# Performance work log

Hardware: AMD Instinct MI355X
Metric: run time of the kernel (lower is better)

Reference implementation:

```python
import math, functools
import jax, jax.numpy as jnp
from jax import lax

D_MODEL = 1024
BATCH = 8
SEQ = 2048
DEPTH = 4
DEC_BATCH = 128
DEC_SEQ = 8
PAST_LEN = 8192

HEAD_DIM = 64
ATTN_W = D_MODEL // 2
N_Q_HEADS = ATTN_W // HEAD_DIM
N_KV_HEADS = N_Q_HEADS // 4
Q_GROUP = N_Q_HEADS // N_KV_HEADS
KV_W = N_KV_HEADS * HEAD_DIM
WINDOW = 128
BLOCK = 128
ROT_DIM = HEAD_DIM // 4
ROPE_THETA = 500000.0
SSM_W = D_MODEL - ATTN_W
SSM_GROUP_CH = 16
N_SSM_GROUPS = SSM_W // SSM_GROUP_CH
SSM_STATE = 64
DT_MIN = 1e-3
DT_MAX = 1e-1
MIX_W = ATTN_W + SSM_W
IN_W = ATTN_W + 2 * KV_W + ATTN_W + 2 * SSM_W
SPLIT_IDX = (ATTN_W, ATTN_W + KV_W, ATTN_W + 2 * KV_W, 2 * ATTN_W + 2 * KV_W,
             2 * ATTN_W + 2 * KV_W + SSM_W)
EPS = 1e-6
NEG_INF = -1e30


def rms_norm(x, g):
    xf = x.astype(jnp.float32)
    y = xf * lax.rsqrt(jnp.mean(xf * xf, axis=-1, keepdims=True) + EPS)
    return (y * g.astype(jnp.float32)).astype(x.dtype)


def rope_partial(x, pos):
    half = ROT_DIM // 2
    inv = ROPE_THETA ** (-jnp.arange(half, dtype=jnp.float32) / half)
    ang = pos.astype(jnp.float32)[:, None] * inv[None, :]
    cos = jnp.cos(ang)[:, None, :].astype(x.dtype)
    sin = jnp.sin(ang)[:, None, :].astype(x.dtype)
    x1 = x[..., :half]
    x2 = x[..., half:ROT_DIM]
    return jnp.concatenate([x1 * cos - x2 * sin, x2 * cos + x1 * sin, x[..., ROT_DIM:]], axis=-1)


def sink_attention(q, k, v, mask, sinks):
    s = jnp.einsum('...qhgd,...khd->...hgqk', q, k).astype(jnp.float32) * (HEAD_DIM ** -0.5)
    s = jnp.where(mask, s, NEG_INF)
    sink = sinks.astype(jnp.float32).reshape(N_KV_HEADS, Q_GROUP)[:, :, None, None]
    m = jnp.maximum(jnp.max(s, axis=-1, keepdims=True), sink)
    p = jnp.exp(s - m)
    p = p / (jnp.sum(p, axis=-1, keepdims=True) + jnp.exp(sink - m))
    return jnp.einsum('...hgqk,...khd->...qhgd', p.astype(v.dtype), v)


def attend_prompt(q, k, v, sinks):
    Bn, L = q.shape[0], q.shape[1]
    nb = L // BLOCK
    qb = q.reshape(Bn, nb, BLOCK, N_KV_HEADS, Q_GROUP, HEAD_DIM)
    kb = k.reshape(Bn, nb, BLOCK, N_KV_HEADS, HEAD_DIM)
    vb = v.reshape(Bn, nb, BLOCK, N_KV_HEADS, HEAD_DIM)
    kk = jnp.concatenate([jnp.concatenate([jnp.zeros_like(kb[:, :1]), kb[:, :-1]], axis=1), kb], axis=2)
    vv = jnp.concatenate([jnp.concatenate([jnp.zeros_like(vb[:, :1]), vb[:, :-1]], axis=1), vb], axis=2)
    blk = jnp.arange(nb)[:, None]
    qpos = blk * BLOCK + jnp.arange(BLOCK)[None, :]
    kpos = (blk - 1) * BLOCK + jnp.arange(2 * BLOCK)[None, :]
    diff = qpos[:, :, None] - kpos[:, None, :]
    mask = (diff >= 0) & (diff <= WINDOW) & (kpos[:, None, :] >= 0)
    out = sink_attention(qb, kk, vv, mask[:, None, None], sinks)
    return out.reshape(Bn, L, ATTN_W)


def attend_sample(buf_k, buf_v, q, k, v, sinks):
    Bn, T = q.shape[0], q.shape[1]
    w = buf_k.shape[1]
    kk = jnp.concatenate([buf_k.astype(k.dtype), k], axis=1)
    vv = jnp.concatenate([buf_v.astype(v.dtype), v], axis=1)
    qpos = PAST_LEN + jnp.arange(T)
    kpos = PAST_LEN - w + jnp.arange(w + T)
    diff = qpos[:, None] - kpos[None, :]
    mask = (diff >= 0) & (diff <= WINDOW)
    qg = q.reshape(Bn, T, N_KV_HEADS, Q_GROUP, HEAD_DIM)
    out = sink_attention(qg, kk, vv, mask, sinks)
    return out.reshape(Bn, T, ATTN_W)


def complex_scan_combine(e1, e2):
    a1r, a1i, b1r, b1i = e1
    a2r, a2i, b2r, b2i = e2
    ar = a1r * a2r - a1i * a2i
    ai = a1r * a2i + a1i * a2r
    br = a2r * b1r - a2i * b1i + b2r
    bi = a2r * b1i + a2i * b1r + b2i
    return (ar, ai, br, bi)


def s5_branch(u, h0_re, h0_im, a_re, a_im, log_dt, b_re, b_im, c_re, c_im, d, w_glu, b_glu):
    f32 = jnp.float32
    Bn, L = u.shape[0], u.shape[1]
    uf = u.astype(f32).reshape(Bn, L, N_SSM_GROUPS, SSM_GROUP_CH)
    a_re = a_re.astype(f32)
    a_im = a_im.astype(f32)
    dt = jnp.exp(log_dt.astype(f32))[:, None]
    mag = jnp.exp(a_re * dt)
    abar_re = mag * jnp.cos(a_im * dt)
    abar_im = mag * jnp.sin(a_im * dt)
    den = a_re * a_re + a_im * a_im
    nr = abar_re - 1.0
    coef_re = (nr * a_re + abar_im * a_im) / den
    coef_im = (abar_im * a_re - nr * a_im) / den
    br = b_re.astype(f32)
    bi = b_im.astype(f32)
    bb_re = coef_re[..., None] * br - coef_im[..., None] * bi
    bb_im = coef_re[..., None] * bi + coef_im[..., None] * br
    bu_re = jnp.einsum('gpc,blgc->blgp', bb_re, uf)
    bu_im = jnp.einsum('gpc,blgc->blgp', bb_im, uf)
    a_seq_re = jnp.broadcast_to(abar_re, (1, L, N_SSM_GROUPS, SSM_STATE))
    a_seq_im = jnp.broadcast_to(abar_im, (1, L, N_SSM_GROUPS, SSM_STATE))
    acum_re, acum_im, hz_re, hz_im = lax.associative_scan(
        complex_scan_combine, (a_seq_re, a_seq_im, bu_re, bu_im), axis=1)
    s_re = h0_re.astype(f32)[:, None]
    s_im = h0_im.astype(f32)[:, None]
    h_re = hz_re + acum_re * s_re - acum_im * s_im
    h_im = hz_im + acum_re * s_im + acum_im * s_re
    y = (jnp.einsum('gcp,blgp->blgc', c_re.astype(f32), h_re)
         - jnp.einsum('gcp,blgp->blgc', c_im.astype(f32), h_im)
         + d.astype(f32) * uf)
    y = jax.nn.gelu(y.reshape(Bn, L, SSM_W))
    y = y * jax.nn.sigmoid(y @ w_glu.astype(f32) + b_glu.astype(f32))
    return y.astype(u.dtype), h_re[:, -1].astype(h0_re.dtype), h_im[:, -1].astype(h0_im.dtype)


def decoder_layer(x, c, pos, attend, h0_re, h0_im, norm_g, w_ada, b_ada, w_in, sinks,
                  a_re, a_im, log_dt, b_re, b_im, c_re, c_im, d, w_glu, b_glu, w_out):
    Bn, L = x.shape[0], x.shape[1]
    mod = jax.nn.silu(c) @ w_ada + b_ada
    shift, scale, gate = jnp.split(mod[:, None, :], 3, axis=-1)
    h = rms_norm(x, norm_g) * (1.0 + scale) + shift
    proj = h @ w_in
    q, k, v, za, u, zs = jnp.split(proj, SPLIT_IDX, axis=-1)
    q = rope_partial(q.reshape(Bn, L, N_Q_HEADS, HEAD_DIM), pos)
    k = rope_partial(k.reshape(Bn, L, N_KV_HEADS, HEAD_DIM), pos)
    v = v.reshape(Bn, L, N_KV_HEADS, HEAD_DIM)
    ya = attend(q, k, v, sinks)
    ys, hT_re, hT_im = s5_branch(u, h0_re, h0_im, a_re, a_im, log_dt, b_re, b_im,
                                 c_re, c_im, d, w_glu, b_glu)
    mix = jnp.concatenate([ya * jax.nn.silu(za), ys * jax.nn.silu(zs)], axis=-1)
    x = x + gate * (mix @ w_out)
    return x, k, v, hT_re, hT_im


def setup_inputs(seed: int = 0) -> dict:
    key = jax.random.key(seed)
    ks = jax.random.split(key, 26)
    f32 = jnp.float32
    win_buf = min(WINDOW, PAST_LEN)
    nrm = lambda k, s: jax.random.normal(k, s, f32)
    return {
        "x_prompt": nrm(ks[0], (BATCH, SEQ, D_MODEL)),
        "x_sample": nrm(ks[1], (DEC_BATCH, DEC_SEQ, D_MODEL)),
        "cache_k": nrm(ks[2], (DEPTH, DEC_BATCH, win_buf, N_KV_HEADS, HEAD_DIM)),
        "cache_v": nrm(ks[3], (DEPTH, DEC_BATCH, win_buf, N_KV_HEADS, HEAD_DIM)),
        "state_ssm_re": 0.3 * nrm(ks[4], (DEPTH, DEC_BATCH, N_SSM_GROUPS, SSM_STATE)),
        "state_ssm_im": 0.3 * nrm(ks[5], (DEPTH, DEC_BATCH, N_SSM_GROUPS, SSM_STATE)),
        "c_prompt": nrm(ks[6], (BATCH, D_MODEL)),
        "c_sample": nrm(ks[7], (DEC_BATCH, D_MODEL)),
        "norm_g": 1.0 + 0.05 * nrm(ks[8], (DEPTH, D_MODEL)),
        "w_ada": 0.3 * D_MODEL ** -0.5 * nrm(ks[9], (DEPTH, D_MODEL, 3 * D_MODEL)),
        "b_ada": 0.01 * nrm(ks[10], (DEPTH, 3 * D_MODEL)),
        "w_in": D_MODEL ** -0.5 * nrm(ks[11], (DEPTH, D_MODEL, IN_W)),
        "attn_sinks": 0.5 * nrm(ks[12], (DEPTH, N_Q_HEADS)),
        "ssm_a_re": -0.5 + 0.01 * nrm(ks[13], (DEPTH, N_SSM_GROUPS, SSM_STATE)),
        "ssm_a_im": math.pi * jnp.arange(SSM_STATE, dtype=f32)
                    + 0.01 * nrm(ks[14], (DEPTH, N_SSM_GROUPS, SSM_STATE)),
        "ssm_log_dt": jax.random.uniform(ks[15], (DEPTH, N_SSM_GROUPS), f32,
                                         math.log(DT_MIN), math.log(DT_MAX)),
        "ssm_b_re": (2 * SSM_GROUP_CH) ** -0.5 * nrm(ks[16], (DEPTH, N_SSM_GROUPS, SSM_STATE, SSM_GROUP_CH)),
        "ssm_b_im": (2 * SSM_GROUP_CH) ** -0.5 * nrm(ks[17], (DEPTH, N_SSM_GROUPS, SSM_STATE, SSM_GROUP_CH)),
        "ssm_c_re": SSM_STATE ** -0.5 * nrm(ks[18], (DEPTH, N_SSM_GROUPS, SSM_GROUP_CH, SSM_STATE)),
        "ssm_c_im": SSM_STATE ** -0.5 * nrm(ks[19], (DEPTH, N_SSM_GROUPS, SSM_GROUP_CH, SSM_STATE)),
        "ssm_d": nrm(ks[20], (DEPTH, N_SSM_GROUPS, SSM_GROUP_CH)),
        "w_glu": SSM_W ** -0.5 * nrm(ks[21], (DEPTH, SSM_W, SSM_W)),
        "b_glu": 0.01 * nrm(ks[22], (DEPTH, SSM_W)),
        "w_out": MIX_W ** -0.5 * nrm(ks[23], (DEPTH, MIX_W, D_MODEL)),
        "final_g": 1.0 + 0.05 * nrm(ks[24], (D_MODEL,)),
    }


def reference(x_prompt, x_sample, cache_k, cache_v, state_ssm_re, state_ssm_im, c_prompt, c_sample,
              norm_g, w_ada, b_ada, w_in, attn_sinks, ssm_a_re, ssm_a_im, ssm_log_dt,
              ssm_b_re, ssm_b_im, ssm_c_re, ssm_c_im, ssm_d, w_glu, b_glu, w_out, final_g):
    win_buf = cache_k.shape[2]
    pos_p = jnp.arange(x_prompt.shape[1])
    pos_s = PAST_LEN + jnp.arange(x_sample.shape[1])
    zeros_state = jnp.zeros((x_prompt.shape[0], N_SSM_GROUPS, SSM_STATE), x_prompt.dtype)
    xp, xs = x_prompt, x_sample
    kp_l, vp_l, srp_l, sip_l = [], [], [], []
    ks_l, vs_l, srs_l, sis_l = [], [], [], []
    for l in range(DEPTH):
        params = (norm_g[l], w_ada[l], b_ada[l], w_in[l], attn_sinks[l], ssm_a_re[l], ssm_a_im[l],
                  ssm_log_dt[l], ssm_b_re[l], ssm_b_im[l], ssm_c_re[l], ssm_c_im[l], ssm_d[l],
                  w_glu[l], b_glu[l], w_out[l])
        xp, kp, vp, hr, hi = decoder_layer(xp, c_prompt, pos_p, attend_prompt,
                                           zeros_state, zeros_state, *params)
        kp_l.append(kp[:, -win_buf:])
        vp_l.append(vp[:, -win_buf:])
        srp_l.append(hr)
        sip_l.append(hi)
        att_s = functools.partial(attend_sample, cache_k[l], cache_v[l])
        xs, kn, vn, hr_s, hi_s = decoder_layer(xs, c_sample, pos_s, att_s,
                                               state_ssm_re[l], state_ssm_im[l], *params)
        ks_l.append(jnp.concatenate([cache_k[l].astype(kn.dtype), kn], axis=1)[:, -win_buf:])
        vs_l.append(jnp.concatenate([cache_v[l].astype(vn.dtype), vn], axis=1)[:, -win_buf:])
        srs_l.append(hr_s)
        sis_l.append(hi_s)
    y_prompt = rms_norm(xp, final_g)
    y_sample = rms_norm(xs, final_g)
    new_k_prompt = jnp.stack(kp_l)
    new_v_prompt = jnp.stack(vp_l)
    new_ssm_re_prompt = jnp.stack(srp_l)
    new_ssm_im_prompt = jnp.stack(sip_l)
    new_k_sample = jnp.stack(ks_l)
    new_v_sample = jnp.stack(vs_l)
# ... rest of the reference not shown
```

## Files before the change

kernel.hip:

```cpp
#include <hip/hip_runtime.h>
#include <hip/hip_cooperative_groups.h>
#include <cstdio>
namespace cg = cooperative_groups;


#define USE_XCC_MAP 0
#define REP_PREP 1
#define REP_MOD 1
#define REP_NORM 1
#define REP_INPROJ 1
#define REP_ATTN 1
#define REP_GLU 1
#define REP_OUT0 1
typedef unsigned short u16;
using bf16x8 = __attribute__((ext_vector_type(8))) short;
using s16x4  = __attribute__((ext_vector_type(4))) short;
using f32x4  = __attribute__((ext_vector_type(4))) float;
using f32x16 = __attribute__((ext_vector_type(16))) float;
using u32x2  = __attribute__((ext_vector_type(2))) unsigned;
using u32x4  = __attribute__((ext_vector_type(4))) unsigned;
typedef __bf16 bf16_2 __attribute__((ext_vector_type(2)));
typedef float float_2 __attribute__((ext_vector_type(2)));
#define DI __device__ __forceinline__

constexpr int D = 1024, NB = 8, SEQ = 2048, DEPTH = 4, DB = 128, DS = 8;
constexpr int NTOK_P = NB * SEQ;
constexpr int NTOK = NTOK_P + DB * DS;
constexpr int INW = 2304;
constexpr int NROWS_C = NB + DB;
constexpr int PAST = 8192;
constexpr int TCH = 16;
constexpr int NCH_P = NTOK_P / TCH;
constexpr size_t O_KP = 17825792, O_VP = 18350080, O_SRP = 18874368, O_SIP = 18939904,
                 O_KS = 19005440, O_VS = 27394048, O_SRS = 35782656, O_SIS = 36831232;

struct Params {
  const float *x_prompt, *x_sample, *cache_k, *cache_v, *st_re, *st_im, *c_prompt, *c_sample,
      *norm_g, *w_ada, *b_ada, *w_in, *sinks, *a_re, *a_im, *log_dt, *b_re, *b_im, *c_re, *c_im,
      *ssm_d, *w_glu, *b_glu, *w_out, *final_g;
  float* out;
  char* ws;
  int phase_lo, phase_hi;
};
constexpr size_t al256(size_t x) { return (x + 255) & ~(size_t)255; }
constexpr int LDA = 1088;
constexpr int LDH = 576;
constexpr int LDV = 2112;
constexpr int LDB1 = 320;
constexpr int LDB2 = 448;
constexpr size_t W_WT_IN = 0;
constexpr size_t W_WT_GLU = W_WT_IN + al256((size_t)4 * 2304 * LDA * 2);
constexpr size_t W_WT_OUT = W_WT_GLU + al256((size_t)4 * 512 * LDH * 2);
constexpr size_t W_SC = W_WT_OUT + al256((size_t)4 * 1024 * LDA * 2);
constexpr size_t W_MOD = W_SC + al256((size_t)256 * 1024 * 2);
constexpr size_t W_MIX = W_MOD + al256((size_t)4 * NROWS_C * 3072 * 4);
constexpr size_t W_HN = W_MIX;
constexpr size_t W_WT_ADA = W_MIX;
constexpr size_t W_Q = W_MIX + al256((size_t)NTOK * LDA * 2);
constexpr size_t W_YG = W_Q + al256((size_t)NTOK * LDH * 2);
constexpr size_t W_K = W_YG + al256((size_t)NTOK * LDH * 2);
constexpr size_t W_VT = W_K + al256((size_t)NTOK * 128 * 2);
constexpr size_t W_ZA = W_VT + al256(((size_t)NB * 128 * LDV + (size_t)DB * 128 * 8) * 2);
constexpr size_t W_U = W_ZA + al256((size_t)NTOK * LDH * 2);
constexpr size_t W_ZS = W_U + al256((size_t)NTOK * LDH * 2);
constexpr size_t W_BT1 = W_ZS + al256((size_t)NTOK * LDH * 2);
constexpr size_t W_BT2 = W_BT1 + al256((size_t)128 * 128 * LDB1 * 2);
constexpr size_t W_APOW = W_BT2 + al256((size_t)128 * 256 * LDB2 * 2);
constexpr size_t W_CARRY_P = W_APOW + al256((size_t)128 * 256 * 4);
constexpr size_t W_CARRY_S = W_CARRY_P + al256((size_t)NCH_P * 32 * 128 * 2);
constexpr size_t W_ROPE = W_CARRY_S + al256((size_t)DB * 32 * 128 * 2);
constexpr size_t W_BAR = W_ROPE + al256((size_t)2 * 2056 * 8 * 4);
constexpr size_t W_QUEUE = W_BAR + (size_t)3456 * 4;
constexpr size_t W_TOTAL = W_BAR + al256((size_t)(3456 + 4 * 16 * 64) * 4);


DI int TID() { int t = threadIdx.x; asm volatile("" : "+v"(t)); return t; }
DI int BID() { int b = blockIdx.x; asm volatile("" : "+s"(b)); return b; }
DI char* WS(const Params& p) { size_t z = 0; asm volatile("" : "+s"(z)); return p.ws + z; }
DI float* OUTP(const Params& p) { size_t z = 0; asm volatile("" : "+s"(z)); return p.out + z; }

DI unsigned pack2(float a, float b) {
  float_2 f = {a, b};
  bf16_2 r = __builtin_convertvector(f, bf16_2);
  return __builtin_bit_cast(unsigned, r);
}
DI u16 f2bf(float a) { return (u16)(pack2(a, 0.f) & 0xffffu); }
DI float bf2f(u16 v) { return __uint_as_float(((unsigned)v) << 16); }
DI float silu_f(float x) { return x / (1.f + __expf(-x)); }
DI float sigmoid_f(float x) { return 1.f / (1.f + __expf(-x)); }
DI float gelu_tanh(float x) {
  float u = 0.7978845608028654f * (x + 0.044715f * x * x * x);
  return x / (1.f + __expf(-2.f * u));
}
DI const float* xrow_in(const Params& p, int m) {
  return m < NTOK_P ? p.x_prompt + (size_t)m * D : p.x_sample + (size_t)(m - NTOK_P) * D;
}
DI int brow_of(int m) { return m < NTOK_P ? (m >> 11) : NB + ((m - NTOK_P) >> 3); }
template <int MI, class AL, class EP>
DI void gemm_tile(u16* sm, int m0, int n0, int K, AL al, const u16* __restrict__ Bt, int ldb,
                  int bskip_at, int bskip, EP ep) {
  constexpr int BM = 32 * MI;
  u16* As = sm;
  u16* Bs = sm + 2 * BM * 72;
  const int tid = TID(), lane = tid & 63, wid = tid >> 6;
  const int wr = wid >> 1, wc = wid & 1, fr = lane & 15, fq = lane >> 4;
  const int lrow = tid >> 3, lk = (tid & 7) * 8;
  f32x4 acc[MI][4];
#pragma unroll
  for (int m = 0; m < MI; ++m)
#pragma unroll
    for (int n = 0; n < 4; ++n) acc[m][n] = f32x4{0.f, 0.f, 0.f, 0.f};
  bf16x8 pa0[MI], pb0[4], pa1[MI], pb1[4];
  const int nk = K >> 6;
  auto gload = [&](bf16x8* pa, bf16x8* pb, int kt) {
    int k = kt * 64 + lk;
    int kb = k + (k >= bskip_at ? bskip : 0);
#pragma unroll
    for (int i = 0; i < MI; ++i) pa[i] = al(m0 + lrow + 32 * i, k);
#pragma unroll
    for (int i = 0; i < 4; ++i) pb[i] = *(const bf16x8*)(Bt + (size_t)(n0 + lrow + 32 * i) * ldb + kb);
  };
  auto lstore = [&](const bf16x8* pa, const bf16x8* pb, int buf) {
#pragma unroll
    for (int i = 0; i < MI; ++i) *(bf16x8*)(As + buf * BM * 72 + (lrow + 32 * i) * 72 + lk) = pa[i];
#pragma unroll
    for (int i = 0; i < 4; ++i) *(bf16x8*)(Bs + buf * 9216 + (lrow + 32 * i) * 72 + lk) = pb[i];
  };
  auto compute = [&](int cur) {
    const u16* Ac = As + cur * BM * 72 + (wr * MI * 16 + fr) * 72 + fq * 8;
    const u16* Bc = Bs + cur * 9216 + (wc * 64 + fr) * 72 + fq * 8;
    bf16x8 af[2][MI], bv[2][4];
#pragma unroll
    for (int kk = 0; kk < 2; ++kk) {
#pragma unroll
      for (int n = 0; n < 4; ++n) bv[kk][n] = *(const bf16x8*)(Bc + n * 16 * 72 + kk * 32);
#pragma unroll
      for (int m = 0; m < MI; ++m) af[kk][m] = *(const bf16x8*)(Ac + m * 16 * 72 + kk * 32);
    }
    __builtin_amdgcn_sched_barrier(0);
#pragma unroll
    for (int kk = 0; kk < 2; ++kk)
#pragma unroll
      for (int m = 0; m < MI; ++m)
#pragma unroll
        for (int n = 0; n < 4; ++n)
          acc[m][n] = __builtin_amdgcn_mfma_f32_16x16x32_bf16(af[kk][m], bv[kk][n], acc[m][n], 0, 0, 0);
    __builtin_amdgcn_sched_barrier(0);
  };
  gload(pa0, pb0, 0);
  gload(pa1, pb1, 1);
  lstore(pa0, pb0, 0);
  __syncthreads();
  int kt = 0;
  for (; kt + 2 < nk; kt += 2) {
    gload(pa0, pb0, kt + 2);
    compute(0);
    lstore(pa1, pb1, 1);
    __syncthreads();
    gload(pa1, pb1, kt + 3);
    compute(1);
    lstore(pa0, pb0, 0);
    __syncthreads();
  }
  compute(0);
  lstore(pa1, pb1, 1);
  __syncthreads();
  compute(1);
  __syncthreads();
  float* Cs = (float*)sm;
#pragma unroll
  for (int m = 0; m < MI; ++m)
#pragma unroll
    for (int n = 0; n < 4; ++n)
#pragma unroll
      for (int j = 0; j < 4; ++j)
        Cs[(wr * MI * 16 + m * 16 + fq * 4 + j) * 132 + wc * 64 + n * 16 + fr] = acc[m][n][j];
  __syncthreads();
  ep(Cs);
  __syncthreads();
}
template <int BM, class F>
DI void for_chunks(F f) {
  const int tid = TID();
#pragma unroll 2
  for (int it = 0; it < BM / 16; ++it) {
    int idx = tid + 256 * it;
    f(idx >> 4, (idx & 15) * 8);
  }
}
DI void ld8(const float* s, float* v) {
  float4 a = *(const float4*)s, b = *(const float4*)(s + 4);
  v[0] = a.x; v[1] = a.y; v[2] = a.z; v[3] = a.w; v[4] = b.x; v[5] = b.y; v[6] = b.z; v[7] = b.w;
}
DI void st8(float* d, const float* v) {
  *(float4*)d = float4{v[0], v[1], v[2], v[3]};
  *(float4*)(d + 4) = float4{v[4], v[5], v[6], v[7]};
}
DI void st8bf(u16* d, const float* v) {
  u32x4 o = {pack2(v[0], v[1]), pack2(v[2], v[3]), pack2(v[4], v[5]), pack2(v[6], v[7])};
  *(u32x4*)d = o;
}
DI void st8bf_wt(u16* d, const float* v) {
  u32x4 o = {pack2(v[0], v[1]), pack2(v[2], v[3]), pack2(v[4], v[5]), pack2(v[6], v[7])};
  asm volatile("global_store_dwordx4 %0, %1, off sc0 sc1" :: "v"(d), "v"(o) : "memory");
}
DI void ld8bf(const u16* s, float* v) {
  u32x4 o = *(const u32x4*)s;
#pragma unroll
  for (int e = 0; e < 4; ++e) { v[2 * e] = __uint_as_float(o[e] << 16); v[2 * e + 1] = __uint_as_float(o[e] & 0xffff0000u); }
}

DI void transpose_tile(float* tl, const float* __restrict__ src, int ldn, u16* __restrict__ dst, int ldk, int kt, int nt) {
  const int tid = TID();
#pragma unroll
  for (int i = 0; i < 4; ++i) {
    int kk = (tid >> 4) + 16 * i, c4 = (tid & 15) * 4;
    float4 v = *(const float4*)(src + (size_t)(kt * 64 + kk) * ldn + nt * 64 + c4);
    tl[kk * 65 + c4 + 0] = v.x; tl[kk * 65 + c4 + 1] = v.y; tl[kk * 65 + c4 + 2] = v.z; tl[kk * 65 + c4 + 3] = v.w;
  }
  __syncthreads();
  {
    int n = tid >> 2, ks = (tid & 3) * 16;
    u32x4 o0, o1;
#pragma unroll
    for (int e = 0; e < 4; ++e) {
      o0[e] = pack2(tl[(ks + 2 * e) * 65 + n], tl[(ks + 2 * e + 1) * 65 + n]);
      o1[e] = pack2(tl[(ks + 8 + 2 * e) * 65 + n], tl[(ks + 8 + 2 * e + 1) * 65 + n]);
    }
    u16* d = dst + (size_t)(nt * 64 + n) * ldk + kt * 64 + ks;
    *(u32x4*)d = o0;
    *(u32x4*)(d + 8) = o1;
  }
  __syncthreads();
}
DI void ssm_tables(const Params& p, float* sm, int lg, int cq) {
  float* pwr = sm;            float* pwi = pwr + 17 * 64;
  float* bbr = pwi + 17 * 64; float* bbi = bbr + 1024;
  float* cr = bbi + 1024;     float* ci = cr + 1024;
  float* Kt = ci + 1024;
  const int tid = TID();
  const float dt = expf(p.log_dt[lg]);
  const float* are = p.a_re + lg * 64;
  const float* aim = p.a_im + lg * 64;
  for (int idx = tid; idx < 17 * 64; idx += 256) {
    int pp = idx & 63, tau = idx >> 6;
    float mag = expf(are[pp] * dt * (float)tau);
    float sn, cs;
    sincosf(aim[pp] * dt * (float)tau, &sn, &cs);
    pwr[idx] = mag * cs; pwi[idx] = mag * sn;
  }
  {
    int pp = tid >> 2, c0 = (tid & 3) * 4;
    float ar = are[pp], ai = aim[pp];
    float x = ar * dt, y = ai * dt;
    float sn, cs, sh, chh;
    sincosf(y, &sn, &cs);
    sincosf(0.5f * y, &sh, &chh);
    float em1 = expm1f(x);
    float nr = em1 * cs - 2.f * sh * sh;
    float ni = (em1 + 1.f) * sn;
    float den = ar * ar + ai * ai;
    float cre = (nr * ar + ni * ai) / den;
    float cim = (ni * ar - nr * ai) / den;
#pragma unroll
    for (int e = 0; e < 4; ++e) {
      float br = p.b_re[(size_t)lg * 1024 + pp * 16 + c0 + e];
      float bi = p.b_im[(size_t)lg * 1024 + pp * 16 + c0 + e];
      bbr[pp * 16 + c0 + e] = cre * br - cim * bi;
      bbi[pp * 16 + c0 + e] = cre * bi + cim * br;
    }
  }
  for (int idx = tid; idx < 1024; idx += 256) {
    cr[idx] = p.c_re[(size_t)lg * 1024 + idx];
    ci[idx] = p.c_im[(size_t)lg * 1024 + idx];
  }
  __syncthreads();
#pragma unroll 1
  for (int e = tid; e < 1024; e += 256) {
    int tau = e >> 6, cl = (e >> 4) & 3, c2 = e & 15, c = cq * 4 + cl;
    float s = 0.f;
#pragma unroll 8
    for (int pp = 0; pp < 64; ++pp) {
      float wr_ = pwr[tau * 64 + pp], wi_ = pwi[tau * 64 + pp];
      float br = bbr[pp * 16 + c2], bi = bbi[pp * 16 + c2];
      float zr = wr_ * br - wi_ * bi, zi = wr_ * bi + wi_ * br;
      s += cr[c * 64 + pp] * zr - ci[c * 64 + pp] * zi;
    }
    if (tau == 0 && c == c2) s += p.ssm_d[lg * 16 + c];
    Kt[e] = s;
  }
  __syncthreads();
  u16* bt2 = ((u16*)(WS(p) + W_BT2)) + (size_t)lg * 256 * LDB2;
#pragma unroll 1
  for (int r = 0; r < 64; ++r) {
    int t = r >> 2, cl = r & 3, c = cq * 4 + cl, n = t * 16 + c;
    {
      int k = tid, s = k >> 4, c2 = k & 15;
      float v = (s <= t) ? Kt[((t - s) << 6) + (cl << 4) + c2] : 0.f;
      bt2[n * LDB2 + k] = f2bf(v);
    }
    if (tid < 128) {
      int pp = tid & 63;
      float wr_ = pwr[(t + 1) * 64 + pp], wi_ = pwi[(t + 1) * 64 + pp];
      float crr = cr[c * 64 + pp], cii = ci[c * 64 + pp];
      float v = (tid < 64) ? (crr * wr_ - cii * wi_) : -(crr * wi_ + cii * wr_);
      bt2[n * LDB2 + 256 + tid] = f2bf(v);
    }
  }
  u16* bt1 = ((u16*)(WS(p) + W_BT1)) + (size_t)lg * 128 * LDB1;
  {
    int k = tid, s = k >> 4, c = k & 15;
#pragma unroll 4
    for (int r = 0; r < 32; ++r) {
      int n = cq * 32 + r, pp = n & 63;
      float wr_ = pwr[(15 - s) * 64 + pp], wi_ = pwi[(15 - s) * 64 + pp];
      float br = bbr[pp * 16 + c], bi = bbi[pp * 16 + c];
      float v = (n < 64) ? (wr_ * br - wi_ * bi) : (wr_ * bi + wi_ * br);
      bt1[n * LDB1 + k] = f2bf(v);
    }
  }
  if (cq == 0 && tid < 64) {
    float* ap = ((float*)(WS(p) + W_APOW)) + (size_t)lg * 256;
    ap[tid] = pwr[16 * 64 + tid]; ap[64 + tid] = pwi[16 * 64 + tid];
    ap[128 + tid] = pwr[8 * 64 + tid]; ap[192 + tid] = pwi[8 * 64 + tid];
  }
  __syncthreads();
}

DI void phase_prep(const Params& p, char* smem) {
  const int tid = TID();
  constexpr int N_TAB = 512, N_ROPE = 1, N_SC = 16, N_TR = 6656, N_CP = 1024;
  constexpr int total = N_TAB + N_ROPE + N_SC + N_TR + N_CP;
  for (int it = BID(); it < total; it += gridDim.x) {
    int i = it;
    if (i < N_TAB) { ssm_tables(p, (float*)smem, i >> 2, i & 3); continue; }
    i -= N_TAB;
    if (i < N_ROPE) {
      for (int e = tid; e < 2056 * 8; e += 256) {
        int pi = e >> 3, j = e & 7;
        float pos = (float)(pi < 2048 ? pi : PAST + (pi - 2048));
        float inv = powf(500000.0f, -(float)j / 8.0f);
        float sn, cs;
        sincosf(pos * inv, &sn, &cs);
        ((float*)(WS(p) + W_ROPE))[e] = cs; ((float*)(WS(p) + W_ROPE))[2056 * 8 + e] = sn;
      }
      continue;
    }
    i -= N_ROPE;
    if (i < N_SC) {
      for (int e = tid; e < 16 * 1024; e += 256) {
        int r = i * 16 + (e >> 10), c = e & 1023;
        float v = 0.f;
        if (r < NB) v = silu_f(p.c_prompt[r * D + c]);
        else if (r < NROWS_C) v = silu_f(p.c_sample[(r - NB) * D + c]);
        ((u16*)(WS(p) + W_SC))[r * D + c] = f2bf(v);
      }
      continue;
    }
    i -= N_SC;
    if (i < N_TR) {
      float* tl = (float*)smem;
      if (i < 3072) { int l = i / 768, rem = i % 768; transpose_tile(tl, p.w_ada + (size_t)l * 1024 * 3072, 3072, ((u16*)(WS(p) + W_WT_ADA)) + (size_t)l * 3072 * LDA, LDA, rem / 48, rem % 48); }
      else if (i < 5376) { int j = i - 3072; int l = j / 576, rem = j % 576; transpose_tile(tl, p.w_in + (size_t)l * 1024 * 2304, 2304, ((u16*)(WS(p) + W_WT_IN)) + (size_t)l * 2304 * LDA, LDA, rem / 36, rem % 36); }
      else if (i < 5632) { int j = i - 5376; int l = j / 64, rem = j % 64; transpose_tile(tl, p.w_glu + (size_t)l * 512 * 512, 512, ((u16*)(WS(p) + W_WT_GLU)) + (size_t)l * 512 * LDH, LDH, rem / 8, rem % 8); }
      else { int j = i - 5632; int l = j / 256, rem = j % 256; transpose_tile(tl, p.w_out + (size_t)l * 1024 * 1024, 1024, ((u16*)(WS(p) + W_WT_OUT)) + (size_t)l * 1024 * LDA, LDA, rem / 16, rem % 16); }
      continue;
    }
    i -= N_TR;
    {
      int which = i >> 9, lb = i & 511;
      const float4* src = (const float4*)((which ? p.cache_v : p.cache_k) + (size_t)lb * 16384 + 8 * 128);
      float4* dst = (float4*)(OUTP(p) + (which ? O_VS : O_KS) + (size_t)lb * 16384);
      for (int e = tid; e < 3840; e += 256) dst[e] = src[e];
    }
  }
}
DI void phase_mod(const Params& p, char* smem) {
  constexpr int NT = 12288 / 128;
  for (int t = BID(); t < 2 * NT; t += gridDim.x) {
    int mt = t / NT, nt = t % NT;
    const int m0 = mt * 128, n0 = nt * 128;
    const u16* A = ((u16*)(WS(p) + W_SC));
    auto al = [&](int row, int k) { return *(const bf16x8*)(A + (size_t)row * D + k); };
    auto ep = [&](const float* Cs) {
      const int l = n0 / 3072, cb = n0 - l * 3072;
      float* md = ((float*)(WS(p) + W_MOD));
      for_chunks<128>([&](int row, int c8) {
        int r = m0 + row;
        if (r < NROWS_C) {
          float v[8], b[8];
          ld8(Cs + row * 132 + c8, v);
          ld8(p.b_ada + l * 3072 + cb + c8, b);
#pragma unroll
          for (int e = 0; e < 8; ++e) v[e] += b[e];
          st8(md + ((size_t)l * NROWS_C + r) * 3072 + cb + c8, v);
        }
      });
    };
    gemm_tile<4>((u16*)smem, m0, n0, 1024, al, ((u16*)(WS(p) + W_WT_ADA)), LDA, 1 << 30, 0, ep);
  }
}

DI void phase_norm(const Params& p, int l) {
  const int lane = TID() & 63, wid = TID() >> 6;
  const float* g = p.norm_g + l * D;
  for (int m = BID() * 4 + wid; m < NTOK; m += gridDim.x * 4) {
    const float* xr = (l == 0) ? xrow_in(p, m) : OUTP(p) + (size_t)m * D;
    const float* md = ((float*)(WS(p) + W_MOD)) + ((size_t)l * NROWS_C + brow_of(m)) * 3072;
    float4 v[4];
    float ss = 0.f;
#pragma unroll
    for (int i = 0; i < 4; ++i) {
      v[i] = *(const float4*)(xr + lane * 4 + 256 * i);
      ss += v[i].x * v[i].x + v[i].y * v[i].y + v[i].z * v[i].z + v[i].w * v[i].w;
    }
#pragma unroll
    for (int o = 32; o > 0; o >>= 1) ss += __shfl_xor(ss, o);
    float rstd = rsqrtf(ss * (1.f / D) + 1e-6f);
#pragma unroll
    for (int i = 0; i < 4; ++i) {
      int c = lane * 4 + 256 * i;
      float4 gg = *(const float4*)(g + c);
      float4 sh = *(const float4*)(md + c);
      float4 sc = *(const float4*)(md + 1024 + c);
      float a0 = v[i].x * rstd * gg.x * (1.f + sc.x) + sh.x;
      float a1 = v[i].y * rstd * gg.y * (1.f + sc.y) + sh.y;
      float a2 = v[i].z * rstd * gg.z * (1.f + sc.z) + sh.z;
      float a3 = v[i].w * rstd * gg.w * (1.f + sc.w) + sh.w;
      u32x2 o = {pack2(a0, a1), pack2(a2, a3)};
      *(u32x2*)(((u16*)(WS(p) + W_HN)) + (size_t)m * LDA + c) = o;
    }
  }
}
DI void phase_inproj(const Params& p, char* smem, int l, int vx, int vj) {
  constexpr int NT = INW / 128;
  constexpr int MT = NTOK / 128;
  const u16* Bt = ((u16*)(WS(p) + W_WT_IN)) + (size_t)l * INW * LDA;
  const int xcd = vx, nxb = gridDim.x >> 3;
  constexpr int PW = 9, MX = MT / 8;
  for (int i = vj; i < MX * NT; i += nxb) {
    int panel = i / (MX * PW), r = i - panel * (MX * PW);
    int mt = xcd * MX + r / PW, nt = panel * PW + r % PW;
    const int m0 = mt * 128, n0 = nt * 128;
    const u16* A = ((u16*)(WS(p) + W_HN));
    auto al = [&](int row, int k) { return *(const bf16x8*)(A + (size_t)row * LDA + k); };
    auto ep = [&](const float* Cs) {
      float* out = OUTP(p);
      if (nt < 5) {
        const float* rope = ((float*)(WS(p) + W_ROPE));
        u16* qd = ((u16*)(WS(p) + W_Q));
        u16* kd = ((u16*)(WS(p) + W_K));
        for_chunks<128>([&](int row, int c8) {
          const int m = m0 + row;
          const bool is_p = m < NTOK_P;
          int b, pos, ridx;
          if (is_p) { b = m >> 11; pos = m & 2047; ridx = pos; }
          else { int rr = m - NTOK_P; b = rr >> 3; pos = rr & 7; ridx = 2048 + pos; }
          float v[8];
          const float* c = Cs + row * 132 + c8;
          ld8(c, v);
          const int dd = c8 & 63;
          if (dd < 16) {
            float cs[8], sn[8], o[8];
            ld8(rope + ridx * 8, cs);
            ld8(rope + 2056 * 8 + ridx * 8, sn);
            if (dd == 0) { ld8(c + 8, o);
#pragma unroll
              for (int e = 0; e < 8; ++e) v[e] = v[e] * cs[e] - o[e] * sn[e];
            } else { ld8(c - 8, o);
#pragma unroll
              for (int e = 0; e < 8; ++e) v[e] = v[e] * cs[e] + o[e] * sn[e];
            }
          }
          if (nt < 4) st8bf(qd + (size_t)m * LDH + n0 + c8, v);
          else {
            st8bf(kd + (size_t)m * 128 + c8, v);
            if (is_p) { if (pos >= SEQ - 128) st8(out + O_KP + ((size_t)(l * NB + b) * 128 + (pos - (SEQ - 128))) * 128 + c8, v); }
            else st8(out + O_KS + ((size_t)(l * DB + b) * 128 + 120 + pos) * 128 + c8, v);
          }
        });
      } else if (nt == 5) {
        u16* vT = ((u16*)(WS(p) + W_VT));
        const int tid = TID();
#pragma unroll 2
        for (int it = 0; it < 8; ++it) {
          int idx = tid + 256 * it, col = idx & 127, rg = idx >> 7;
          const int m = m0 + rg * 8;
          float v[8];
#pragma unroll
          for (int e = 0; e < 8; ++e) v[e] = Cs[(rg * 8 + e) * 132 + col];
          if (m < NTOK_P) {
            int b = m >> 11, pos0 = m & 2047;
            st8bf(vT + ((size_t)(b * 128 + col)) * LDV + pos0, v);
            if (pos0 >= SEQ - 128) {
#pragma unroll
              for (int e = 0; e < 8; ++e) out[O_VP + ((size_t)(l * NB + b) * 128 + (pos0 + e - (SEQ - 128))) * 128 + col] = v[e];
            }
          } else {
            int b = (m - NTOK_P) >> 3;
            st8bf(vT + (size_t)NB * 128 * LDV + ((size_t)(b * 128 + col)) * 8, v);
#pragma unroll
            for (int e = 0; e < 8; ++e) out[O_VS + ((size_t)(l * DB + b) * 128 + 120 + e) * 128 + col] = v[e];
          }
        }
      } else {
        u16* dst; int cb;
        if (nt < 10) { dst = ((u16*)(WS(p) + W_ZA)); cb = n0 - 768; }
        else if (nt < 14) { dst = ((u16*)(WS(p) + W_U)); cb = n0 - 1280; }
        else { dst = ((u16*)(WS(p) + W_ZS)); cb = n0 - 1792; }
        const bool is_u = (nt >= 10) && (nt < 14);
        for_chunks<128>([&](int row, int c8) {
          float v[8];
          ld8(Cs + row * 132 + c8, v);
          const int c = cb + c8;
          if (is_u) st8bf(dst + ((size_t)(c >> 4) * NTOK + (m0 + row)) * 16 + (c & 15), v);
          else st8bf(dst + (size_t)(m0 + row) * LDH + c, v);
        });
      }
    };
    gemm_tile<4>((u16*)smem, m0, n0, 1024, al, Bt, LDA, 1 << 30, 0, ep);
  }
}

DI int crow(int i, int h) { return (i & 3) + 8 * (i >> 2) + 4 * h; }

template <bool SAMPLE>
DI void attn_task(const Params& p, int l, const u16* Ks, const u16* Vt, int VS, int koff, int kp0,
                  const u16* qptr, int qp, float sink, int tok_base, int head_base) {
  const int lane = TID() & 63, r = lane & 31, h = lane >> 5;
  bf16x8 qf[4];
#pragma unroll
  for (int s = 0; s < 4; ++s) qf[s] = *(const bf16x8*)(qptr + 16 * s + 8 * h);
  f32x16 sc[5];
#pragma unroll
  for (int t = 0; t < 5; ++t) {
    f32x16 acc;
#pragma unroll
    for (int i = 0; i < 16; ++i) acc[i] = 0.f;
#pragma unroll
    for (int s = 0; s < 4; ++s) {
      bf16x8 a = *(const bf16x8*)(Ks + (koff + t * 32 + r) * 72 + 16 * s + 8 * h);
      acc = __builtin_amdgcn_mfma_f32_32x32x16_bf16(a, qf[s], acc, 0, 0, 0);
    }
    sc[t] = acc;
  }
  float m = sink;
#pragma unroll
  for (int t = 0; t < 5; ++t)
#pragma unroll
    for (int i = 0; i < 16; ++i) {
      int kp = kp0 + koff + t * 32 + crow(i, h);
      int df = qp - kp;
      bool valid = (df >= 0) && (df <= 128) && (kp >= 0);
// ... 298 lines not shown
  for (;;) {
    if (threadIdx.x == 0) *q_slot = (int)atomicAdd(base, 1u);
    __syncthreads();
    const int it = __builtin_amdgcn_readfirstlane(*q_slot);
    __syncthreads();
    if (it >= 1696) break;
    if (it < 256) {
      const int b = it >> 5, g = it & 31;
      ssm_g1_tile(p, smem, l, it);
      __threadfence_block();
      asm volatile("s_waitcnt vmcnt(0)" ::: "memory");
      __syncthreads();
      ssm_y_tile(p, smem, l, b * 64 + g);
      ssm_y_tile(p, smem, l, b * 64 + 32 + g);
      chain_done(base + (1 + b) * 64);
    } else if (it < 288) {
      ssm_g1_tile(p, smem, l, it);
      __threadfence_block();
      asm volatile("s_waitcnt vmcnt(0)" ::: "memory");
      __syncthreads();
      ssm_y_tile(p, smem, l, 512 + (it - 256));
      chain_done(base + 9 * 64);
    } else if (it < 800) {
      attn_prompt_item(p, smem, l, it - 288);
    } else if (it < 1056) {
      attn_sample_item(p, smem, l, it - 800);
    } else if (it < 1568) {
      const int t = it - 1056, mt = t >> 2, nt = t & 3;
      wait_chains(base + (1 + (mt >> 4)) * 64, 32u * 256u);
      glu_tile<4>(p, smem, l, mt * 128, nt * 128);
    } else {
      const int t = it - 1568, mt = t >> 2, nt = t & 3;
      wait_chains(base + 9 * 64, 32u * 256u);
      glu_tile<1>(p, smem, l, NTOK_P + mt * 32, nt * 128);
    }
  }
}

template <int MI>
DI void outproj_tile(const Params& p, char* smem, int l, int m0, int n0) {
  constexpr int BM = 32 * MI;
  const u16* Bt = ((u16*)(WS(p) + W_WT_OUT)) + (size_t)l * 1024 * LDA;
  const u16* A = ((u16*)(WS(p) + W_MIX));
  auto al = [&](int row, int k) { return *(const bf16x8*)(A + (size_t)row * LDA + k); };
  auto ep = [&](const float* Cs) {
    float* out = OUTP(p);
    const float* md = ((float*)(WS(p) + W_MOD));
    for_chunks<BM>([&](int row, int c8) {
      const int m = m0 + row, col = n0 + c8;
      float v[8], gt[8], xo[8];
      ld8(Cs + row * 132 + c8, v);
      ld8(md + ((size_t)l * NROWS_C + brow_of(m)) * 3072 + 2048 + col, gt);
      ld8((l == 0) ? xrow_in(p, m) + col : out + (size_t)m * D + col, xo);
#pragma unroll
      for (int e = 0; e < 8; ++e) v[e] = xo[e] + gt[e] * v[e];
      st8(out + (size_t)m * D + col, v);
    });
  };
  gemm_tile<MI>((u16*)smem, m0, n0, 1024, al, Bt, LDA, 1 << 30, 0, ep);
}
DI void phase_outproj(const Params& p, char* smem, int l, int vx, int vj) {
  const int xcd = vx, nxb = gridDim.x >> 3;
  for (int i = vj; i < 16 * 8; i += nxb) outproj_tile<4>(p, smem, l, (xcd * 16 + i / 8) * 128, (i % 8) * 128);
  for (int i = vj; i < 4 * 8; i += nxb) outproj_tile<1>(p, smem, l, NTOK_P + (xcd * 4 + i / 8) * 32, (i % 8) * 128);
}

DI void phase_final(const Params& p) {
  const int lane = TID() & 63, wid = TID() >> 6;
  for (int m = BID() * 4 + wid; m < NTOK; m += gridDim.x * 4) {
    float* xr = OUTP(p) + (size_t)m * D;
    float4 v[4];
    float ss = 0.f;
#pragma unroll
    for (int i = 0; i < 4; ++i) {
      v[i] = *(const float4*)(xr + lane * 4 + 256 * i);
      ss += v[i].x * v[i].x + v[i].y * v[i].y + v[i].z * v[i].z + v[i].w * v[i].w;
    }
#pragma unroll
    for (int o = 32; o > 0; o >>= 1) ss += __shfl_xor(ss, o);
    float rstd = rsqrtf(ss * (1.f / D) + 1e-6f);
#pragma unroll
    for (int i = 0; i < 4; ++i) {
      int c = lane * 4 + 256 * i;
      float4 gg = *(const float4*)(p.final_g + c);
      float4 o = {v[i].x * rstd * gg.x, v[i].y * rstd * gg.y, v[i].z * rstd * gg.z, v[i].w * rstd * gg.w};
      *(float4*)(xr + c) = o;
    }
  }
}

#define XB_TMO      128
#define XB_XCNT(j)  (256  + 64 * (j))
#define XB_XSUB(j)  (1280 + 64 * (j))
#define XB_XGEN(j)  (2304 + 64 * (j))
#define XB_TOP      3328
#define XB_TOPGEN   3392
#define XCD_BAR_WORDS 3456
#define XB_SPIN_CAP (1u << 18)
#define LAS __attribute__((address_space(3)))
DI unsigned xb_ld(unsigned* p)              { return __hip_atomic_load(p, __ATOMIC_RELAXED, __HIP_MEMORY_SCOPE_AGENT); }
DI unsigned xb_add(unsigned* p, unsigned v) { return __hip_atomic_fetch_add(p, v, __ATOMIC_RELAXED, __HIP_MEMORY_SCOPE_AGENT); }
DI unsigned xb_xcc_id() { return (unsigned)__builtin_amdgcn_s_getreg((3 << 11) | 20) & 0xFu; }
#define XB_SPIN(cond, bar) do { unsigned _sp = 0; while (cond) { __builtin_amdgcn_s_sleep(1); \
    if ((++_sp & 255u) == 0u) { if (xb_ld(&(bar)[XB_TMO])) break; if (_sp > XB_SPIN_CAP) { atomicAdd(&(bar)[XB_TMO], 1u); break; } } } } while (0)
struct XcdBarrier { unsigned* bar; unsigned x; volatile LAS unsigned* st; };
DI XcdBarrier xcd_barrier_post(unsigned* bar, volatile LAS unsigned* st) {
  XcdBarrier b; b.bar = bar; b.x = xb_xcc_id(); b.st = st;
  if (threadIdx.x == 0) st[2] = xb_add(&bar[XB_XCNT(b.x)], 1u);
  return b;
}
DI void xcd_barrier_complete(unsigned* bar, unsigned x, unsigned& nloc, unsigned& nx, unsigned& bal) {
  const unsigned G = gridDim.x * gridDim.y * gridDim.z;
  unsigned sum, cnt, mine, sp = 0u, even;
  for (;;) {
    sum = 0u; cnt = 0u; mine = 0u; even = 1u;
#pragma unroll
    for (unsigned j = 0; j < 16; ++j) { const unsigned c = xb_ld(&bar[XB_XCNT(j)]); sum += c; cnt += (c > 0u) ? 1u : 0u; mine = (j == x) ? c : mine;
      if (c != ((j < 8u) ? (G >> 3) : 0u)) even = 0u; }
    if (sum == G) break;
    __builtin_amdgcn_s_sleep(1);
    if ((++sp & 255u) == 0u) { if (xb_ld(&bar[XB_TMO])) break; if (sp > XB_SPIN_CAP) { atomicAdd(&bar[XB_TMO], 1u); break; } }
  }
  nloc = mine > 0u ? mine : 1u; nx = cnt > 0u ? cnt : 1u;
  bal = (sum == G && even) ? 2u : 1u;
}
DI void xcd_barrier(const XcdBarrier& b) {
  asm volatile("s_waitcnt vmcnt(0)" ::: "memory");
  __syncthreads();
  if (threadIdx.x == 0) {
    unsigned* bar = b.bar;
    __builtin_amdgcn_s_waitcnt(0);
    unsigned nloc = b.st[0], nx = b.st[1];
    if (nloc == 0u) { unsigned bal; xcd_barrier_complete(bar, b.x, nloc, nx, bal); b.st[0] = nloc; b.st[1] = nx; b.st[3] = bal; }
    const unsigned old = xb_add(&bar[XB_XSUB(b.x)], 1u);
    const unsigned gen = old / nloc;
    if (old + 1u == (gen + 1u) * nloc) {
      __builtin_amdgcn_fence(__ATOMIC_RELEASE, "agent");
      asm volatile("s_waitcnt vmcnt(0)" ::: "memory");
      const unsigned og = xb_add(&bar[XB_TOP], 1u);
      const unsigned tg = og / nx;
      if (og + 1u == (tg + 1u) * nx) xb_add(&bar[XB_TOPGEN], 1u);
      else XB_SPIN(xb_ld(&bar[XB_TOPGEN]) == tg, bar);
      __builtin_amdgcn_fence(__ATOMIC_ACQUIRE, "agent");
      xb_add(&bar[XB_XGEN(b.x)], 1u);
      asm volatile("s_waitcnt vmcnt(0)" ::: "memory");
    } else {
      XB_SPIN(xb_ld(&bar[XB_XGEN(b.x)]) == gen, bar);
      __builtin_amdgcn_fence(__ATOMIC_ACQUIRE, "agent");
      asm volatile("s_waitcnt vmcnt(0)" ::: "memory");
    }
  }
  __syncthreads();
}
constexpr int N_PHASES = 2 + 4 * DEPTH + 1;

__global__ void __launch_bounds__(256, 2) fwd_kernel(Params p) {
  __shared__ __attribute__((aligned(16))) char smem[73728];
  __shared__ uint4 xb_words;
  __shared__ int q_slot;
  cg::grid_group grid = cg::this_grid();
  if (threadIdx.x == 0) xb_words = make_uint4(0u, 0u, 0u, 0u);
  __syncthreads();
  XcdBarrier xb = xcd_barrier_post((unsigned*)(p.ws + W_BAR), (volatile LAS unsigned*)&xb_words);
  if (p.phase_lo < 0) grid.sync();
  for (int ph = p.phase_lo; ph < p.phase_hi; ++ph) {
    int vx = BID() & 7, vj = BID() >> 3;
    if (USE_XCC_MAP && xb.st[3] == 2u) { vx = (int)xb.x; vj = (int)xb.st[2]; }
    vx = __builtin_amdgcn_readfirstlane(vx); vj = __builtin_amdgcn_readfirstlane(vj);
    if (ph == 0) { for (int r = 0; r < REP_PREP; ++r) phase_prep(p, smem); }
    else if (ph == 1) { for (int r = 0; r < REP_MOD; ++r) phase_mod(p, smem); }
    else if (ph == N_PHASES - 1) phase_final(p);
    else {
      int l = (ph - 2) / 4, s = (ph - 2) % 4;
      switch (s) {
        case 0: for (int r = 0; r < REP_NORM; ++r) phase_norm(p, l); break;
        case 1: for (int r = 0; r < REP_INPROJ; ++r) phase_inproj(p, smem, l, vx, vj); break;
        case 2: phase_attn(p, smem, l, &q_slot); break;
        default: phase_outproj(p, smem, l, vx, vj); break;
      }
    }
    if (ph + 1 < p.phase_hi) xcd_barrier(xb);
  }
}

extern "C" void kernel_launch(void* const* d_in, const int* in_sizes, int n_in, void* d_out, int out_size,
                              void* d_ws, size_t ws_size, hipStream_t stream) {
  static int grid_blocks = 0;
  if (!grid_blocks) {
    int dev = 0, cus = 0, per_cu = 0;
    hipGetDevice(&dev);
    hipDeviceGetAttribute(&cus, hipDeviceAttributeMultiprocessorCount, dev);
    hipOccupancyMaxActiveBlocksPerMultiprocessor(&per_cu, fwd_kernel, 256, 0);
    if (per_cu > 2) per_cu = 2;
    if (per_cu < 1) per_cu = 1;
    grid_blocks = cus * per_cu;
  }
  Params p{};
  const float** fp = (const float**)&p;
  for (int i = 0; i < 25; ++i) fp[i] = (const float*)d_in[i];
  p.out = (float*)d_out;
  p.ws = (char*)d_ws;
  if (W_TOTAL > ws_size) fprintf(stderr, "workspace too small: need %zu have %zu\n", (size_t)W_TOTAL, ws_size);
  hipMemsetAsync((char*)d_ws + W_BAR, 0, (size_t)(3456 + 4 * 16 * 64) * 4, stream);
  p.phase_lo = 0; p.phase_hi = N_PHASES;
  void* args[] = {&p};
  hipError_t e = hipLaunchCooperativeKernel((void*)fwd_kernel, dim3(grid_blocks), dim3(256), args, 0, stream);
  if (e != hipSuccess) fprintf(stderr, "cooperative launch failed: %s (grid %d)\n", hipGetErrorString(e), grid_blocks);
}
```

Measured before the change: 1.581 ms.

## Fuse adaLN modulation GEMM into prep phase with per-tile dependency counters

Removes the separate modulation phase and its grid-wide barrier. The modulation GEMM tiles are appended to the prep work list, and each one waits on per-column-tile counters that the ada-weight transpose tiles signal after write-through stores. The GEMM now builds the SiLU of the conditioning vectors on the fly instead of reading a precomputed buffer, and uses 64-row tiles. This adds spin-wait dependencies inside the prep phase, which can deadlock or stall if tiles are scheduled badly, and it repeats the SiLU work across column tiles.

New measurement: 1.560 ms. Within noise of the previous version (-1.3%).

```diff
diff --git a/kernel.hip b/kernel.hip
--- a/kernel.hip
+++ b/kernel.hip
@@ -71,7 +71,8 @@
 constexpr size_t W_ROPE = W_CARRY_S + al256((size_t)DB * 32 * 128 * 2);
 constexpr size_t W_BAR = W_ROPE + al256((size_t)2 * 2056 * 8 * 4);
 constexpr size_t W_QUEUE = W_BAR + (size_t)3456 * 4;
-constexpr size_t W_TOTAL = W_BAR + al256((size_t)(3456 + 4 * 16 * 64) * 4);
+constexpr size_t W_MODCNT = W_QUEUE + (size_t)4 * 16 * 64 * 4;
+constexpr size_t W_TOTAL = W_BAR + al256((size_t)(3456 + 4 * 16 * 64 + 96 * 16) * 4);
 
 
 DI int TID() { int t = threadIdx.x; asm volatile("" : "+v"(t)); return t; }
@@ -210,7 +211,9 @@
   for (int e = 0; e < 4; ++e) { v[2 * e] = __uint_as_float(o[e] << 16); v[2 * e + 1] = __uint_as_float(o[e] & 0xffff0000u); }
 }
 
-DI void transpose_tile(float* tl, const float* __restrict__ src, int ldn, u16* __restrict__ dst, int ldk, int kt, int nt) {
+DI void chain_done(unsigned* cnt);
+DI void wait_chains(unsigned* cnt, unsigned need);
+DI void transpose_tile(float* tl, const float* __restrict__ src, int ldn, u16* __restrict__ dst, int ldk, int kt, int nt, unsigned* cnt = nullptr) {
   const int tid = TID();
 #pragma unroll
   for (int i = 0; i < 4; ++i) {
@@ -228,10 +231,15 @@
       o1[e] = pack2(tl[(ks + 8 + 2 * e) * 65 + n], tl[(ks + 8 + 2 * e + 1) * 65 + n]);
     }
     u16* d = dst + (size_t)(nt * 64 + n) * ldk + kt * 64 + ks;
-    *(u32x4*)d = o0;
-    *(u32x4*)(d + 8) = o1;
-  }
-  __syncthreads();
+    if (cnt) {
+      asm volatile("global_store_dwordx4 %0, %1, off sc0 sc1" :: "v"(d), "v"(o0) : "memory");
+      asm volatile("global_store_dwordx4 %0, %1, off offset:16 sc0 sc1" :: "v"(d), "v"(o1) : "memory");
+    } else {
+      *(u32x4*)d = o0;
+      *(u32x4*)(d + 8) = o1;
+    }
+  }
+  if (cnt) chain_done(cnt); else __syncthreads();
 }
 DI void ssm_tables(const Params& p, float* sm, int lg, int cq) {
   float* pwr = sm;            float* pwi = pwr + 17 * 64;
@@ -327,10 +335,12 @@
   __syncthreads();
 }
 
+DI void mod_tile(const Params& p, char* smem, int t);
 DI void phase_prep(const Params& p, char* smem) {
   const int tid = TID();
   constexpr int N_TAB = 512, N_ROPE = 1, N_SC = 16, N_TR = 6656, N_CP = 1024;
-  constexpr int total = N_TAB + N_ROPE + N_SC + N_TR + N_CP;
+  constexpr int N_MOD = 288;
+  constexpr int total = N_TAB + N_ROPE + N_SC + N_TR + N_CP + N_MOD;
   for (int it = BID(); it < total; it += gridDim.x) {
     int i = it;
     if (i < N_TAB) { ssm_tables(p, (float*)smem, i >> 2, i & 3); continue; }
@@ -360,45 +370,54 @@
     i -= N_SC;
     if (i < N_TR) {
       float* tl = (float*)smem;
-      if (i < 3072) { int l = i / 768, rem = i % 768; transpose_tile(tl, p.w_ada + (size_t)l * 1024 * 3072, 3072, ((u16*)(WS(p) + W_WT_ADA)) + (size_t)l * 3072 * LDA, LDA, rem / 48, rem % 48); }
+      if (i < 3072) { int l = i / 768, rem = i % 768; transpose_tile(tl, p.w_ada + (size_t)l * 1024 * 3072, 3072, ((u16*)(WS(p) + W_WT_ADA)) + (size_t)l * 3072 * LDA, LDA, rem / 48, rem % 48, (unsigned*)(WS(p) + W_MODCNT) + (l * 24 + (rem % 48) / 2) * 16); }
       else if (i < 5376) { int j = i - 3072; int l = j / 576, rem = j % 576; transpose_tile(tl, p.w_in + (size_t)l * 1024 * 2304, 2304, ((u16*)(WS(p) + W_WT_IN)) + (size_t)l * 2304 * LDA, LDA, rem / 36, rem % 36); }
       else if (i < 5632) { int j = i - 5376; int l = j / 64, rem = j % 64; transpose_tile(tl, p.w_glu + (size_t)l * 512 * 512, 512, ((u16*)(WS(p) + W_WT_GLU)) + (size_t)l * 512 * LDH, LDH, rem / 8, rem % 8); }
       else { int j = i - 5632; int l = j / 256, rem = j % 256; transpose_tile(tl, p.w_out + (size_t)l * 1024 * 1024, 1024, ((u16*)(WS(p) + W_WT_OUT)) + (size_t)l * 1024 * LDA, LDA, rem / 16, rem % 16); }
       continue;
     }
     i -= N_TR;
-    {
+    if (i < N_CP) {
       int which = i >> 9, lb = i & 511;
       const float4* src = (const float4*)((which ? p.cache_v : p.cache_k) + (size_t)lb * 16384 + 8 * 128);
       float4* dst = (float4*)(OUTP(p) + (which ? O_VS : O_KS) + (size_t)lb * 16384);
       for (int e = tid; e < 3840; e += 256) dst[e] = src[e];
-    }
-  }
-}
-DI void phase_mod(const Params& p, char* smem) {
-  constexpr int NT = 12288 / 128;
-  for (int t = BID(); t < 2 * NT; t += gridDim.x) {
-    int mt = t / NT, nt = t % NT;
-    const int m0 = mt * 128, n0 = nt * 128;
-    const u16* A = ((u16*)(WS(p) + W_SC));
-    auto al = [&](int row, int k) { return *(const bf16x8*)(A + (size_t)row * D + k); };
-    auto ep = [&](const float* Cs) {
-      const int l = n0 / 3072, cb = n0 - l * 3072;
-      float* md = ((float*)(WS(p) + W_MOD));
-      for_chunks<128>([&](int row, int c8) {
-        int r = m0 + row;
-        if (r < NROWS_C) {
-          float v[8], b[8];
-          ld8(Cs + row * 132 + c8, v);
-          ld8(p.b_ada + l * 3072 + cb + c8, b);
-#pragma unroll
-          for (int e = 0; e < 8; ++e) v[e] += b[e];
-          st8(md + ((size_t)l * NROWS_C + r) * 3072 + cb + c8, v);
-        }
-      });
-    };
-    gemm_tile<4>((u16*)smem, m0, n0, 1024, al, ((u16*)(WS(p) + W_WT_ADA)), LDA, 1 << 30, 0, ep);
-  }
+      continue;
+    }
+    i -= N_CP;
+    mod_tile(p, smem, i);
+  }
+}
+DI void mod_tile(const Params& p, char* smem, int t) {
+  const int mt = t / 96, nt = t % 96;
+  const int m0 = mt * 64, n0 = nt * 128;
+  const int l = n0 / 3072, cb = n0 - l * 3072;
+  wait_chains((unsigned*)(WS(p) + W_MODCNT) + (l * 24 + cb / 128) * 16, 32u * 256u);
+  auto al = [&](int row, int k) {
+    u32x4 o = {0u, 0u, 0u, 0u};
+    if (row < NROWS_C) {
+      const float* c = (row < NB) ? p.c_prompt + (size_t)row * D + k : p.c_sample + (size_t)(row - NB) * D + k;
+      float4 a = *(const float4*)c, bb = *(const float4*)(c + 4);
+      o[0] = pack2(silu_f(a.x), silu_f(a.y)); o[1] = pack2(silu_f(a.z), silu_f(a.w));
+      o[2] = pack2(silu_f(bb.x), silu_f(bb.y)); o[3] = pack2(silu_f(bb.z), silu_f(bb.w));
+    }
+    return __builtin_bit_cast(bf16x8, o);
+  };
+  auto ep = [&](const float* Cs) {
+    float* md = ((float*)(WS(p) + W_MOD));
+    for_chunks<64>([&](int row, int c8) {
+      int r = m0 + row;
+      if (r < NROWS_C) {
+        float v[8], b[8];
+        ld8(Cs + row * 132 + c8, v);
+        ld8(p.b_ada + l * 3072 + cb + c8, b);
+#pragma unroll
+        for (int e = 0; e < 8; ++e) v[e] += b[e];
+        st8(md + ((size_t)l * NROWS_C + r) * 3072 + cb + c8, v);
+      }
+    });
+  };
+  gemm_tile<2>((u16*)smem, m0, n0, 1024, al, ((u16*)(WS(p) + W_WT_ADA)), LDA, 1 << 30, 0, ep);
 }
 
 DI void phase_norm(const Params& p, int l) {
@@ -1003,7 +1022,7 @@
   }
   __syncthreads();
 }
-constexpr int N_PHASES = 2 + 4 * DEPTH + 1;
+constexpr int N_PHASES = 1 + 4 * DEPTH + 1;
 
 __global__ void __launch_bounds__(256, 2) fwd_kernel(Params p) {
   __shared__ __attribute__((aligned(16))) char smem[73728];
@@ -1018,11 +1037,10 @@
     int vx = BID() & 7, vj = BID() >> 3;
     if (USE_XCC_MAP && xb.st[3] == 2u) { vx = (int)xb.x; vj = (int)xb.st[2]; }
     vx = __builtin_amdgcn_readfirstlane(vx); vj = __builtin_amdgcn_readfirstlane(vj);
-    if (ph == 0) { for (int r = 0; r < REP_PREP; ++r) phase_prep(p, smem); }
-    else if (ph == 1) { for (int r = 0; r < REP_MOD; ++r) phase_mod(p, smem); }
+    if (ph == 0) phase_prep(p, smem);
     else if (ph == N_PHASES - 1) phase_final(p);
     else {
-      int l = (ph - 2) / 4, s = (ph - 2) % 4;
+      int l = (ph - 1) / 4, s = (ph - 1) % 4;
       switch (s) {
         case 0: for (int r = 0; r < REP_NORM; ++r) phase_norm(p, l); break;
         case 1: for (int r = 0; r < REP_INPROJ; ++r) phase_inproj(p, smem, l, vx, vj); break;
@@ -1052,7 +1070,7 @@
   p.out = (float*)d_out;
   p.ws = (char*)d_ws;
   if (W_TOTAL > ws_size) fprintf(stderr, "workspace too small: need %zu have %zu\n", (size_t)W_TOTAL, ws_size);
-  hipMemsetAsync((char*)d_ws + W_BAR, 0, (size_t)(3456 + 4 * 16 * 64) * 4, stream);
+  hipMemsetAsync((char*)d_ws + W_BAR, 0, (size_t)(3456 + 4 * 16 * 64 + 96 * 16) * 4, stream);
   p.phase_lo = 0; p.phase_hi = N_PHASES;
   void* args[] = {&p};
   hipError_t e = hipLaunchCooperativeKernel((void*)fwd_kernel, dim3(grid_blocks), dim3(256), args, 0, stream);
```
